# Kernel tuning notes

Hardware: AMD Instinct MI355X
Metric: run time of the kernel (lower is better)

## Reference

```python
import jax, jax.numpy as jnp
from jax import lax
import numpy as np

D_MODEL = 1024
BATCH = 8
SEQ = 4096
DEPTH = 2

CHUNK = 64
NORM_EPS = 1e-5

RWKV_HEAD_DIM = 64
RWKV_WIDTH = D_MODEL
RWKV_HEADS = RWKV_WIDTH // RWKV_HEAD_DIM
RWKV_DECAY_RANK = 64
RWKV_ICL_RANK = 64
RWKV_GATE_RANK = 160
RWKV_GN_EPS = 64e-5

HGRN_HEAD_DIM = 128
HGRN_WIDTH = D_MODEL
HGRN_HEADS = HGRN_WIDTH // HGRN_HEAD_DIM

SSM_WIDTH = 2 * D_MODEL
SSM_HEAD_DIM = 64
SSM_HEADS = SSM_WIDTH // SSM_HEAD_DIM
SSM_GROUPS = 4
SSM_HEADS_PER_GROUP = SSM_HEADS // SSM_GROUPS
SSM_STATE = 128
SSM_CONV_WIDTH = 4
SSM_CONV_DIM = SSM_WIDTH + 2 * SSM_GROUPS * SSM_STATE

N_BRANCHES = 3
FFN_HIDDEN = ((8 * D_MODEL + 3 * 256 - 1) // (3 * 256)) * 256

RWKV_COLS = 3 * RWKV_WIDTH + RWKV_DECAY_RANK + RWKV_ICL_RANK + RWKV_GATE_RANK
HGRN_COLS = 4 * HGRN_WIDTH
SSM_COLS = SSM_WIDTH + SSM_CONV_DIM + SSM_HEADS
GATE_COLS = N_BRANCHES * D_MODEL
OFF_HGRN = RWKV_COLS
OFF_SSM = OFF_HGRN + HGRN_COLS
OFF_GATE = OFF_SSM + SSM_COLS
IN_COLS = OFF_GATE + GATE_COLS


def rmsnorm(x, gain):
    xf = x.astype(jnp.float32)
    y = xf * lax.rsqrt(jnp.mean(xf * xf, axis=-1, keepdims=True) + NORM_EPS)
    return (y * gain.astype(jnp.float32)).astype(x.dtype)


def to_chunks(t):
    b, s = t.shape[:2]
    return jnp.swapaxes(t.reshape(b, s // CHUNK, CHUNK, *t.shape[2:]), 0, 1)


def from_chunks(t):
    n, b = t.shape[:2]
    return jnp.swapaxes(t, 0, 1).reshape(b, n * CHUNK, *t.shape[3:])


def causal_mask():
    return jnp.tril(jnp.ones((CHUNK, CHUNK), dtype=bool))


def rwkv7_mixer(u, mu, w0, w_up, a0, a_up, g_up, k_k, k_a, r_k, gn_w, gn_b):
    b, s, _ = u.shape
    f32 = jnp.float32
    hd = (RWKV_HEADS, RWKV_HEAD_DIM)
    u_prev = jnp.pad(u, ((0, 0), (1, 0), (0, 0)))[:, :-1]
    u = u + (u_prev - u) * mu
    bounds = np.cumsum([RWKV_WIDTH, RWKV_WIDTH, RWKV_WIDTH, RWKV_DECAY_RANK, RWKV_ICL_RANK]).tolist()
    r, k, v, xw, xa, xg = jnp.split(u, bounds, axis=-1)
    log_w = -jnp.exp(-jax.nn.softplus(-(w0 + jnp.tanh(xw) @ w_up)) - 0.5)
    a = jax.nn.sigmoid(a0 + xa @ a_up)
    g = jax.nn.sigmoid(xg) @ g_up
    heads = lambda t: t.astype(f32).reshape(b, s, *hd)
    r, k, v, a, log_w = heads(r), heads(k), heads(v), heads(a), heads(log_w)
    kk = k * k_k.astype(f32).reshape(hd)
    kk = kk / jnp.maximum(jnp.sqrt(jnp.sum(kk * kk, axis=-1, keepdims=True)), 1e-12)
    k = k * (1.0 + (a - 1.0) * k_a.astype(f32).reshape(hd))

    def step(state, inp):
        r_t, w_t, k_t, v_t, ka_t, kb_t = inp
        sa = jnp.einsum('bhvk,bhk->bhv', state, ka_t)
        state = (state * w_t[:, :, None, :] + sa[..., None] * kb_t[:, :, None, :]
                 + v_t[..., None] * k_t[:, :, None, :])
        return state, jnp.einsum('bhvk,bhk->bhv', state, r_t)

    xs = tuple(jnp.moveaxis(t, 1, 0) for t in (r, jnp.exp(log_w), k, v, -kk, kk * a))
    state0 = jnp.zeros((b, RWKV_HEADS, RWKV_HEAD_DIM, RWKV_HEAD_DIM), f32)
    _, o = lax.scan(step, state0, xs)
    o = jnp.moveaxis(o, 0, 1)
    mean = jnp.mean(o, axis=-1, keepdims=True)
    var = jnp.mean(jnp.square(o - mean), axis=-1, keepdims=True)
    o = (o - mean) * lax.rsqrt(var + RWKV_GN_EPS) * gn_w.astype(f32).reshape(hd) + gn_b.astype(f32).reshape(hd)
    o = o + jnp.sum(r * k * r_k.astype(f32), axis=-1, keepdims=True) * v
    return o.reshape(b, s, RWKV_WIDTH).astype(u.dtype) * g


def hgrn2_mixer(u, lb, gn_w):
    b, s, _ = u.shape
    f32 = jnp.float32
    hd = (HGRN_HEADS, HGRN_HEAD_DIM)
    q, f_pre, i, g = jnp.split(u, 4, axis=-1)
    heads = lambda t: t.astype(f32).reshape(b, s, *hd)
    lb = lb.astype(f32).reshape(hd)
    log_f = jnp.logaddexp(jnp.log(lb), jnp.log1p(-lb) + jax.nn.log_sigmoid(heads(f_pre)))
    k = -jnp.expm1(log_f)
    q = jax.nn.silu(heads(q))
    v = heads(i)
    mask = causal_mask()[None, :, :, None, None]

    def step(state, inp):
        q_c, k_c, v_c, lf_c = inp
        cum = jnp.cumsum(lf_c, axis=1)
        decay = jnp.exp(jnp.where(mask, cum[:, :, None] - cum[:, None, :], -jnp.inf))
        scores = jnp.einsum('bthd,btshd,bshd->bths', q_c, decay, k_c)
        o = (jnp.einsum('bths,bshv->bthv', scores, v_c)
             + jnp.einsum('bthd,bhdv->bthv', q_c * jnp.exp(cum), state))
        last = cum[:, -1]
        state = (jnp.exp(last)[..., None] * state
                 + jnp.einsum('bshd,bshv->bhdv', k_c * jnp.exp(last[:, None] - cum), v_c))
        return state, o

    state0 = jnp.zeros((b, HGRN_HEADS, HGRN_HEAD_DIM, HGRN_HEAD_DIM), f32)
    _, o = lax.scan(step, state0, tuple(to_chunks(t) for t in (q, k, v, log_f)))
    o = from_chunks(o)
    o = o * lax.rsqrt(jnp.mean(o * o, axis=-1, keepdims=True) + NORM_EPS) * gn_w.astype(f32).reshape(hd)
    return o.reshape(b, s, HGRN_WIDTH).astype(u.dtype) * jax.nn.sigmoid(g)


def mamba2_mixer(u, conv_w, conv_b, dt_bias, a_log, d_skip, gn_w):
    b, s, _ = u.shape
    f32 = jnp.float32
    gh = (SSM_GROUPS, SSM_HEADS_PER_GROUP)
    z, xbc, dt = jnp.split(u, [SSM_WIDTH, SSM_WIDTH + SSM_CONV_DIM], axis=-1)
    xpad = jnp.pad(xbc, ((0, 0), (SSM_CONV_WIDTH - 1, 0), (0, 0)))
    conv = conv_b + sum(xpad[:, j:j + s] * conv_w[:, j] for j in range(SSM_CONV_WIDTH))
    xbc = jax.nn.silu(conv)
    x, bm, cm = jnp.split(xbc, [SSM_WIDTH, SSM_WIDTH + SSM_GROUPS * SSM_STATE], axis=-1)
    x = x.astype(f32).reshape(b, s, *gh, SSM_HEAD_DIM)
    bm = bm.astype(f32).reshape(b, s, SSM_GROUPS, SSM_STATE)
    cm = cm.astype(f32).reshape(b, s, SSM_GROUPS, SSM_STATE)
    dt = jax.nn.softplus(dt.astype(f32) + dt_bias.astype(f32)).reshape(b, s, *gh)
    log_a = dt * (-jnp.exp(a_log.astype(f32))).reshape(gh)
    mask = causal_mask()[None, :, :, None, None]

    def step(state, inp):
        x_c, b_c, c_c, dt_c, la_c = inp
        cum = jnp.cumsum(la_c, axis=1)
        decay = jnp.exp(jnp.where(mask, cum[:, :, None] - cum[:, None, :], -jnp.inf))
        cb = jnp.einsum('btgn,bsgn->btsg', c_c, b_c)
        y = jnp.einsum('btsg,btsgh,bsgh,bsghp->btghp', cb, decay, dt_c, x_c)
        y = y + jnp.einsum('btgn,bghpn->btghp', c_c, state) * jnp.exp(cum)[..., None]
        last = cum[:, -1]
        w_s = jnp.exp(last[:, None] - cum) * dt_c
        state = (jnp.exp(last)[..., None, None] * state
                 + jnp.einsum('bsgn,bsgh,bsghp->bghpn', b_c, w_s, x_c))
        return state, y

    state0 = jnp.zeros((b, *gh, SSM_HEAD_DIM, SSM_STATE), f32)
    _, y = lax.scan(step, state0, tuple(to_chunks(t) for t in (x, bm, cm, dt, log_a)))
    y = from_chunks(y) + d_skip.astype(f32).reshape(*gh, 1) * x
    y = y.reshape(b, s, SSM_WIDTH) * jax.nn.silu(z.astype(f32))
    y = y.reshape(b, s, SSM_GROUPS, SSM_WIDTH // SSM_GROUPS)
    y = y * lax.rsqrt(jnp.mean(y * y, axis=-1, keepdims=True) + NORM_EPS)
    return (y.reshape(b, s, SSM_WIDTH) * gn_w.astype(f32)).astype(u.dtype)


def setup_inputs(seed: int = 0) -> dict:
    key = jax.random.key(seed)
    ks = iter(jax.random.split(key, 40))
    L, D = DEPTH, D_MODEL
    nrm = lambda shape, scale: scale * jax.random.normal(next(ks), shape, jnp.float32)
    unif = lambda shape, lo, hi: jax.random.uniform(next(ks), shape, jnp.float32, lo, hi)
    x = nrm((BATCH, SEQ, D), 1.0)
    norm_mix = 1.0 + nrm((L, D), 0.02)
    w_in = nrm((L, D, IN_COLS), D ** -0.5)
    rwkv_mu = unif((L, RWKV_COLS), 0.0, 1.0)
    rwkv_w0 = unif((L, RWKV_WIDTH), -4.0, 0.0)
    rwkv_w_up = nrm((L, RWKV_DECAY_RANK, RWKV_WIDTH), 0.5 * RWKV_DECAY_RANK ** -0.5)
    rwkv_a0 = nrm((L, RWKV_WIDTH), 0.5)
    rwkv_a_up = nrm((L, RWKV_ICL_RANK, RWKV_WIDTH), 0.5 * RWKV_ICL_RANK ** -0.5)
    rwkv_g_up = nrm((L, RWKV_GATE_RANK, RWKV_WIDTH), RWKV_GATE_RANK ** -0.5)
    rwkv_k_k = 0.85 + nrm((L, RWKV_WIDTH), 0.02)
    rwkv_k_a = 1.0 + nrm((L, RWKV_WIDTH), 0.02)
    rwkv_r_k = nrm((L, RWKV_HEADS, RWKV_HEAD_DIM), 0.1)
    rwkv_gn_w = 1.0 + nrm((L, RWKV_WIDTH), 0.02)
    rwkv_gn_b = nrm((L, RWKV_WIDTH), 0.02)
    hgrn_lb_logits = nrm((L, HGRN_WIDTH), 0.5)
    hgrn_gn_w = 1.0 + nrm((L, HGRN_WIDTH), 0.02)
    ssm_conv_w = nrm((L, SSM_CONV_DIM, SSM_CONV_WIDTH), SSM_CONV_WIDTH ** -0.5)
    ssm_conv_b = nrm((L, SSM_CONV_DIM), 0.02)
    dt0 = jnp.exp(unif((L, SSM_HEADS), float(np.log(1e-3)), float(np.log(1e-1))))
    ssm_dt_bias = dt0 + jnp.log(-jnp.expm1(-dt0))
    ssm_a_log = jnp.log(unif((L, SSM_HEADS), 1.0, 16.0))
    ssm_d = 1.0 + nrm((L, SSM_HEADS), 0.1)
    ssm_gn_w = 1.0 + nrm((L, SSM_WIDTH), 0.02)
    w_branch = jnp.concatenate([nrm((L, RWKV_WIDTH, D), RWKV_WIDTH ** -0.5),
                                nrm((L, HGRN_WIDTH, D), HGRN_WIDTH ** -0.5),
                                nrm((L, SSM_WIDTH, D), SSM_WIDTH ** -0.5)], axis=1)
    w_out = nrm((L, D, D), D ** -0.5)
    norm_ffn = 1.0 + nrm((L, D), 0.02)
    w_ffn_in = nrm((L, D, 2 * FFN_HIDDEN), D ** -0.5)
    w_ffn_out = nrm((L, FFN_HIDDEN, D), FFN_HIDDEN ** -0.5)
    norm_final = 1.0 + nrm((D,), 0.02)
    return {'x': x, 'norm_mix': norm_mix, 'w_in': w_in,
            'rwkv_mu': rwkv_mu, 'rwkv_w0': rwkv_w0, 'rwkv_w_up': rwkv_w_up, 'rwkv_a0': rwkv_a0,
            'rwkv_a_up': rwkv_a_up, 'rwkv_g_up': rwkv_g_up, 'rwkv_k_k': rwkv_k_k, 'rwkv_k_a': rwkv_k_a,
            'rwkv_r_k': rwkv_r_k, 'rwkv_gn_w': rwkv_gn_w, 'rwkv_gn_b': rwkv_gn_b,
            'hgrn_lb_logits': hgrn_lb_logits, 'hgrn_gn_w': hgrn_gn_w,
            'ssm_conv_w': ssm_conv_w, 'ssm_conv_b': ssm_conv_b, 'ssm_dt_bias': ssm_dt_bias,
            'ssm_a_log': ssm_a_log, 'ssm_d': ssm_d, 'ssm_gn_w': ssm_gn_w,
            'w_branch': w_branch, 'w_out': w_out, 'norm_ffn': norm_ffn,
            'w_ffn_in': w_ffn_in, 'w_ffn_out': w_ffn_out, 'norm_final': norm_final}

# ... rest of the reference not shown
```

## Files before the change

kernel.hip:

```cpp
#include <hip/hip_runtime.h>
#include <hip/hip_cooperative_groups.h>
#include <stdint.h>
#include <stdio.h>
namespace cg = cooperative_groups;

typedef unsigned short u16;
using bf16x8 = __attribute__((ext_vector_type(8))) short;
using f32x4  = __attribute__((ext_vector_type(4))) float;
using u32x4 = __attribute__((ext_vector_type(4))) unsigned int;
using u32x2 = __attribute__((ext_vector_type(2))) unsigned int;

#define DM 1024
#define SEQ 4096
#define TTOK 32768
#define SL 512
#define NSEG 8
#define RS 4096
#define NTHR 256
#ifndef SCANPROBE
#define SCANPROBE 0
#endif

constexpr size_t al(size_t x) { return (x + 255) & ~(size_t)255; }
constexpr size_t WIN = 0;
// ... 28 lines not shown
constexpr size_t O_PK = al(O_PR + (size_t)RS * 1024 * 2);
constexpr size_t O_PV = al(O_PK + (size_t)RS * 1024 * 2);
constexpr size_t O_PKA = al(O_PV + (size_t)RS * 1024 * 2);
constexpr size_t O_PKB = al(O_PKA + (size_t)RS * 1024 * 2);
constexpr size_t O_BONUS = al(O_PKB + (size_t)RS * 1024 * 2);
constexpr size_t O_SO = al(O_BONUS + (size_t)RS * 16 * 4);
constexpr size_t O_Y = al(O_SO + (size_t)RS * 4096 * 4);
constexpr size_t O_MERGED = al(O_Y + (size_t)RS * 4096 * 2);
constexpr size_t O_STRW = al(O_MERGED + (size_t)RS * 1024 * 2);
constexpr size_t O_STHG = al(O_STRW + (size_t)128 * 64 * 64 * 4);
constexpr size_t O_STSS = al(O_STHG + (size_t)64 * 128 * 128 * 4);
constexpr size_t O_END = al(O_STSS + (size_t)256 * 64 * 128 * 4);
constexpr size_t O_H2 = O_H;
constexpr size_t O_HID = al(O_H2 + (size_t)TTOK * 1024 * 2);
constexpr size_t O_END2 = al(O_HID + (size_t)TTOK * 2816 * 2);
constexpr size_t O_HK = O_END;
constexpr size_t O_GATES2 = al(O_HK + (size_t)RS * 1024 * 2);
constexpr size_t O_BAR = al(O_GATES2 + (size_t)RS * 3072 * 2);
static_assert(O_BAR + 16384 <= (size_t)536870912, "ws overflow");
static_assert(O_END2 <= (size_t)536870912, "ws overflow2");

#define LAS __attribute__((address_space(3)))
struct Params { const float* in[28]; float* out; char* ws; };
typedef const __attribute__((address_space(4))) Params* PP;

enum { PH_WCONV = 0, PH_NORM1, PH_INPROJ, PH_ELEM, PH_LORA, PH_RPREP, PH_SCAN, PH_POST, PH_MERGE, PH_OUT,
       PH_NORM2, PH_FFI, PH_FFO, PH_FINAL };

__device__ __forceinline__ float bf2f(u16 u) { return __uint_as_float(((unsigned)u) << 16); }
__device__ __forceinline__ u16 f2bf(float f) { unsigned u = __float_as_uint(f); u += 0x7fffu + ((u >> 16) & 1u); return (u16)(u >> 16); }
__device__ __forceinline__ float sigm(float x) { return 1.f / (1.f + __expf(-x)); }
__device__ __forceinline__ float wave_sum(float x) {
#pragma unroll
  for (int o = 32; o; o >>= 1) x += __shfl_xor(x, o);
  return x;
}
__device__ __forceinline__ f32x4 cvt4(u32x2 v) {
  f32x4 r; r.x = __uint_as_float(v.x << 16); r.y = __uint_as_float(v.x & 0xffff0000u);
  r.z = __uint_as_float(v.y << 16); r.w = __uint_as_float(v.y & 0xffff0000u); return r;
}
template <int CTRL> __device__ __forceinline__ float dppf(float x) {
  return __int_as_float(__builtin_amdgcn_update_dpp(0, __float_as_int(x), CTRL, 0xF, 0xF, true));
}
__device__ __forceinline__ float red16(float x) {
  x += dppf<0xB1>(x); x += dppf<0x4E>(x); x += dppf<0x141>(x); x += dppf<0x140>(x); return x;
}
__device__ __forceinline__ unsigned pk2(float a, float b) { return (unsigned)f2bf(a) | ((unsigned)f2bf(b) << 16); }
__device__ __forceinline__ u32x2 pack4(float a, float b, float c, float d) {
  u32x2 r; r.x = (unsigned)f2bf(a) | ((unsigned)f2bf(b) << 16); r.y = (unsigned)f2bf(c) | ((unsigned)f2bf(d) << 16); return r;
}
__device__ __forceinline__ f32x4 f4z() { return (f32x4){0.f, 0.f, 0.f, 0.f}; }
__device__ __forceinline__ f32x4 sigm4(f32x4 x) { f32x4 r; r[0] = sigm(x[0]); r[1] = sigm(x[1]); r[2] = sigm(x[2]); r[3] = sigm(x[3]); return r; }
__device__ __forceinline__ u32x2 pack4v(f32x4 x) { return pack4(x[0], x[1], x[2], x[3]); }
__device__ __forceinline__ float red4(float x) { x += dppf<0xB1>(x); x += dppf<0x4E>(x); return x; }
__device__ __forceinline__ float red8(float x) {
  x += dppf<0xB1>(x); x += dppf<0x4E>(x); x += dppf<0x141>(x); return x;
}

__device__ __forceinline__ int tidx() { int t = threadIdx.x; asm volatile("" : "+v"(t)); return t; }
__device__ __forceinline__ int remap_col(int kind, int n, int nsrc) {
  if (kind == 0) return n < nsrc ? n : -1;
  if (kind == 1) {
    if (n < 3456) return n < 3360 ? n : -1;
    if (n < 7552) return 3360 + (n - 3456);
    if (n < 12800) { int c = n - 7552; return c < 5152 ? 7456 + c : -1; }
    return 12608 + (n - 12800);
  }
  int blk = n >> 5, w = n & 31;
  return w < 16 ? blk * 16 + w : 2816 + blk * 16 + (w - 16);
}
__device__ __forceinline__ void tconv(const float* __restrict__ src, int K, int Nsrc, u16* __restrict__ dst, int Kpad, int Npad,
                      int kind, int bid, int nb, char* smem) {
  float(*tile)[65] = (float(*)[65])smem;
  const int tn = Npad >> 6, tk = Kpad >> 6, tid = tidx();
  for (int t = bid; t < tn * tk; t += nb) {
    const int n0 = (t % tn) << 6, k0 = (t / tn) << 6;
    const int nn = tid & 63, c = remap_col(kind, n0 + nn, Nsrc);
#pragma unroll
    for (int i = 0; i < 16; i++) {
      int kk = (tid >> 6) + 4 * i, k = k0 + kk;
      tile[kk][nn] = (k < K && c >= 0) ? src[(size_t)k * Nsrc + c] : 0.f;
    }
    __syncthreads();
#pragma unroll
    for (int i = 0; i < 16; i++) {
      int n2 = (tid >> 6) + 4 * i, kk = tid & 63;
      dst[(size_t)(n0 + n2) * Kpad + k0 + kk] = f2bf(tile[kk][n2]);
    }
    __syncthreads();
  }
}
__device__ __forceinline__ void ph_wconv(PP p, int bid, int nb, char* smem) {
  for (int l = 0; l < 2; l++) {
    u16* W = (u16*)(p->ws + O_W) + (size_t)l * W_LAYER;
    tconv(p->in[2] + (size_t)l * 1024 * 15680, 1024, 15680, W + WIN, 1024, 15872, 1, bid, nb, smem);
    tconv(p->in[5] + (size_t)l * 64 * 1024, 64, 1024, W + WWUP, 64, 1024, 0, bid, nb, smem);
    tconv(p->in[7] + (size_t)l * 64 * 1024, 64, 1024, W + WAUP, 64, 1024, 0, bid, nb, smem);
    tconv(p->in[8] + (size_t)l * 160 * 1024, 160, 1024, W + WGUP, 192, 1024, 0, bid, nb, smem);
    tconv(p->in[22] + (size_t)l * 4096 * 1024, 4096, 1024, W + WBR, 4096, 1024, 0, bid, nb, smem);
    tconv(p->in[23] + (size_t)l * 1024 * 1024, 1024, 1024, W + WOUT, 1024, 1024, 0, bid, nb, smem);
    tconv(p->in[25] + (size_t)l * 1024 * 5632, 1024, 5632, W + WFFI, 1024, 5632, 2, bid, nb, smem);
    tconv(p->in[26] + (size_t)l * 2816 * 1024, 2816, 1024, W + WFFO, 2816, 1024, 0, bid, nb, smem);
  }
}

__device__ __forceinline__ void rmsnorm_rows(const float* __restrict__ xs, const float* __restrict__ gain, u16* dst, float* dstf,
                             int nrows, int mode, int seg, int bid, int nb) {
  const int lane = tidx() & 63, wv = tidx() >> 6;
  for (int r = bid * 4 + wv; r < nrows; r += nb * 4) {
    size_t srow = (mode == 0) ? ((size_t)(r >> 9) * SEQ + seg * SL + (r & 511)) : (size_t)r;
    const float4* xp = (const float4*)(xs + srow * DM);
    float4 v[4]; float ss = 0.f;
#pragma unroll
    for (int i = 0; i < 4; i++) { v[i] = xp[lane + 64 * i]; ss += v[i].x * v[i].x + v[i].y * v[i].y + v[i].z * v[i].z + v[i].w * v[i].w; }
    ss = wave_sum(ss);
    float rstd = rsqrtf(ss * (1.f / DM) + 1e-5f);
#pragma unroll
    for (int i = 0; i < 4; i++) {
      float4 g = ((const float4*)gain)[lane + 64 * i];
      float a = v[i].x * rstd * g.x, b = v[i].y * rstd * g.y, c = v[i].z * rstd * g.z, d = v[i].w * rstd * g.w;
      if (mode == 2) { float4 o; o.x = a; o.y = b; o.z = c; o.w = d; ((float4*)(dstf + (size_t)r * DM))[lane + 64 * i] = o; }
      else { uint2 o; o.x = (unsigned)f2bf(a) | ((unsigned)f2bf(b) << 16); o.y = (unsigned)f2bf(c) | ((unsigned)f2bf(d) << 16);
             ((uint2*)(dst + (size_t)r * DM))[lane + 64 * i] = o; }
    }
  }
}

#define WAIT_V(n) asm volatile("s_waitcnt vmcnt(%0)" ::"n"(n) : "memory")
#define WAIT_L(n) asm volatile("s_waitcnt lgkmcnt(%0)" ::"n"(n) : "memory")
#define RAW_BARRIER() do { WAIT_L(0); __builtin_amdgcn_s_barrier(); } while (0)
template <int MI>
__device__ __forceinline__ void gemm_kloop(const u16* __restrict__ A, int lda, const u16* __restrict__ B, int ldb, int nkt,
                                           f32x4 (&acc)[MI][4], char* smem) {
  constexpr int NA = MI / 2, ABYTES = MI * 32 * 64, STB = ABYTES + 8192, NST = (MI == 4) ? 4 : 3, LPT = NA + 2;
  const int tid = tidx(), lane = tid & 63, wave = tid >> 6, wm = wave >> 1, wn = wave & 1;
  const int wu = __builtin_amdgcn_readfirstlane(wave);
  const u16* ga[NA]; const u16* gb[2];
#pragma unroll
  for (int i = 0; i < NA; i++) {
    const int r = (wu * NA + i) * 16 + (lane >> 2), kc = (lane & 3) ^ ((r >> 2) & 3);
    ga[i] = A + (size_t)r * lda + kc * 8;
  }
#pragma unroll
  for (int i = 0; i < 2; i++) {
    const int r = (wu * 2 + i) * 16 + (lane >> 2), kc = (lane & 3) ^ ((r >> 2) & 3);
    gb[i] = B + (size_t)r * ldb + kc * 8;
  }
  LAS char* sm = (LAS char*)smem;
#define GSTAGE(st_, kt_) { \
    _Pragma("unroll") for (int i = 0; i < NA; i++) \
      __builtin_amdgcn_global_load_lds((const unsigned*)(ga[i] + (kt_) * 32), (LAS unsigned*)(sm + (st_) * STB + (wu * NA + i) * 1024), 16, 0, 0); \
    _Pragma("unroll") for (int i = 0; i < 2; i++) \
      __builtin_amdgcn_global_load_lds((const unsigned*)(gb[i] + (kt_) * 32), (LAS unsigned*)(sm + (st_) * STB + ABYTES + (wu * 2 + i) * 1024), 16, 0, 0); }
  __syncthreads();
#pragma unroll
  for (int s0 = 0; s0 < NST - 1; s0++) if (s0 < nkt) GSTAGE(s0, s0)
  const int frow = lane & 15, fg = lane >> 4;
  const int fo = (frow * 4 + (fg ^ ((frow >> 2) & 3))) * 16;
  const int offA = (wm * MI * 16) * 64 + fo, offB = ABYTES + (wn * 64) * 64 + fo;
  int st = 0;
#pragma unroll 1
  for (int kt = 0; kt < nkt; kt++) {
    if (NST == 4) { if (kt + 2 < nkt) WAIT_V(2 * LPT); else if (kt + 1 < nkt) WAIT_V(LPT); else WAIT_V(0); }
    else { if (kt + 1 < nkt) WAIT_V(LPT); else WAIT_V(0); }
    RAW_BARRIER();
    if (kt + NST - 1 < nkt) { const int sn = (st + NST - 1 >= NST) ? st - 1 : st + NST - 1; GSTAGE(sn, kt + NST - 1) }
    const LAS char* sp = sm + st * STB;
    bf16x8 af[MI], bfr[4];
#pragma unroll
    for (int i = 0; i < MI; i++) af[i] = *(const LAS bf16x8*)(sp + offA + i * 1024);
#pragma unroll
    for (int i = 0; i < 4; i++) bfr[i] = *(const LAS bf16x8*)(sp + offB + i * 1024);
    __builtin_amdgcn_s_setprio(1);
#pragma unroll
    for (int i = 0; i < MI; i++)
#pragma unroll
      for (int j = 0; j < 4; j++) acc[i][j] = __builtin_amdgcn_mfma_f32_16x16x32_bf16(bfr[j], af[i], acc[i][j], 0, 0, 0);
    __builtin_amdgcn_s_setprio(0);
    st = (st + 1 == NST) ? 0 : st + 1;
  }
  RAW_BARRIER();
}
#define ACC_ZERO(acc) { _Pragma("unroll") for (int i = 0; i < (int)(sizeof(acc) / sizeof(acc[0])); i++) _Pragma("unroll") for (int j = 0; j < 4; j++) acc[i][j] = (f32x4){0.f, 0.f, 0.f, 0.f}; }
#define EPI_LOOP(BODY) { constexpr int MI_ = (int)(sizeof(acc) / sizeof(acc[0])); const int lane_ = tidx() & 63, wave_ = tidx() >> 6, wm_ = wave_ >> 1, wn_ = wave_ & 1; \
  _Pragma("unroll") for (int i = 0; i < MI_; i++) { _Pragma("unroll") for (int j = 0; j < 4; j++) { \
    const int row = m0 + wm_ * (MI_ * 16) + i * 16 + (lane_ & 15); const int col = n0 + wn_ * 64 + j * 16 + (lane_ >> 4) * 4; const f32x4 v = acc[i][j]; BODY } \
    asm volatile("" ::: "memory"); } }
#define EPI_LOOP2(LOAD, STORE) { constexpr int MI_ = (int)(sizeof(acc) / sizeof(acc[0])); const int lane_ = tidx() & 63, wave_ = tidx() >> 6, wm_ = wave_ >> 1, wn_ = wave_ & 1; \
  _Pragma("unroll") for (int i = 0; i < MI_; i++) { f32x4 l0[4], l1[4]; \
    _Pragma("unroll") for (int j = 0; j < 4; j++) { \
      const int row = m0 + wm_ * (MI_ * 16) + i * 16 + (lane_ & 15); const int col = n0 + wn_ * 64 + j * 16 + (lane_ >> 4) * 4; LOAD } \
    asm volatile("" ::: "memory"); \
    _Pragma("unroll") for (int j = 0; j < 4; j++) { \
      const int row = m0 + wm_ * (MI_ * 16) + i * 16 + (lane_ & 15); const int col = n0 + wn_ * 64 + j * 16 + (lane_ >> 4) * 4; const f32x4 v = acc[i][j]; STORE } \
    asm volatile("" ::: "memory"); } }
#define COLJ(j) (n0 + ((tidx() >> 6) & 1) * 64 + (j) * 16 + ((tidx() & 63) >> 4) * 4)
__device__ __forceinline__ void ph_inproj(PP p, int layer, int seg, int bid, int nb, char* smem) {
  const u16* W = (const u16*)(p->ws + O_W) + (size_t)layer * W_LAYER + WIN;
  const u16* H = (const u16*)(p->ws + O_H);
  u16* urw = (u16*)(p->ws + O_URW); u16* hq = (u16*)(p->ws + O_HQ); u16* hv = (u16*)(p->ws + O_HV); u16* hg = (u16*)(p->ws + O_HG);
  float* hw = (float*)(p->ws + O_HW); u16* hk = (u16*)(p->ws + O_HK); u16* sz = (u16*)(p->ws + O_SZ); u16* sxbc = (u16*)(p->ws + O_SXBC);
  float* sdt = (float*)(p->ws + O_SDT); u16* gates = (u16*)(p->ws + ((seg & 1) ? O_GATES2 : O_GATES));
  const float* lbl = p->in[14];
  const float* dtb = p->in[18] + layer * 32;
  for (int t = bid; t < 16 * 124; t += nb) {
    const int m0 = (t & 15) * 256, n0 = (t >> 4) * 128;
    f32x4 acc[8][4]; ACC_ZERO(acc);
    gemm_kloop(H + (size_t)m0 * 1024, 1024, W + (size_t)n0 * 1024, 1024, 32, acc, smem);
    if (n0 < 3456) {
      EPI_LOOP({ if (col < 3360) *(u32x2*)(urw + ((size_t)((row >> 9) * 513 + 1 + (row & 511))) * 3456 + col) = pack4v(v); })
    } else if (n0 < 7552) {
      const int which = (n0 - 3456) >> 10;
      if (which == 0) { EPI_LOOP({ int cc = (col - 3456) & 1023; *(u32x2*)(hq + (size_t)row * 1024 + cc) = pack4v(v * sigm4(v)); }) }
      else if (which == 1) {
        f32x4 lbj[4];
#pragma unroll
        for (int j = 0; j < 4; j++) {
          int cc = (COLJ(j) - 3456) & 1023;
          f32x4 l0 = *(const f32x4*)(lbl + cc), l1 = *(const f32x4*)(lbl + 1024 + cc);
#pragma unroll
          for (int e = 0; e < 4; e++) lbj[j][e] = layer == 0 ? 0.f : 1.f / (1.f + __expf(l0[e] - l1[e]));
        }
        EPI_LOOP({ int cc = (col - 3456) & 1023; const f32x4 lb = lbj[j];
                   f32x4 sg = sigm4(v); f32x4 w = lb + (1.f - lb) * sg; f32x4 lf;
                   lf[0] = fmaxf(__logf(w[0]), -60.f); lf[1] = fmaxf(__logf(w[1]), -60.f); lf[2] = fmaxf(__logf(w[2]), -60.f); lf[3] = fmaxf(__logf(w[3]), -60.f);
                   *(f32x4*)(hw + (size_t)row * 1024 + cc) = lf;
                   *(u32x2*)(hk + (size_t)row * 1024 + cc) = pack4v((1.f - lb) * (1.f - sg)); })
      } else if (which == 2) { EPI_LOOP({ int cc = (col - 3456) & 1023; *(u32x2*)(hv + (size_t)row * 1024 + cc) = pack4v(v); }) }
      else { EPI_LOOP({ int cc = (col - 3456) & 1023; *(u32x2*)(hg + (size_t)row * 1024 + cc) = pack4v(sigm4(v)); }) }
    } else if (n0 < 12800) {
      const int c0 = n0 - 7552;
      if (c0 < 2048) { EPI_LOOP({ int c = col - 7552; *(u32x2*)(sz + (size_t)row * 2048 + c) = pack4v(v * sigm4(v)); }) }
      else if (c0 < 5120) { EPI_LOOP({ int c = col - 7552 - 2048; *(u32x2*)(sxbc + ((size_t)((row >> 9) * 515 + 3 + (row & 511))) * 3072 + c) = pack4v(v); }) }
      else {
        f32x4 dbj[4];
#pragma unroll
        for (int j = 0; j < 4; j++) { int c = COLJ(j) - 7552 - 5120; dbj[j] = c < 32 ? *(const f32x4*)(dtb + c) : (f32x4){0.f, 0.f, 0.f, 0.f}; }
        EPI_LOOP({ int c = col - 7552 - 5120; if (c < 32) { f32x4 xx = v + dbj[j]; f32x4 o;
                   o[0] = xx[0] > 20.f ? xx[0] : log1pf(__expf(xx[0])); o[1] = xx[1] > 20.f ? xx[1] : log1pf(__expf(xx[1]));
                   o[2] = xx[2] > 20.f ? xx[2] : log1pf(__expf(xx[2])); o[3] = xx[3] > 20.f ? xx[3] : log1pf(__expf(xx[3]));
                   *(f32x4*)(sdt + (size_t)row * 32 + c) = o; } })
      }
    } else {
      EPI_LOOP({ int c = col - 12800; *(u32x2*)(gates + (size_t)row * 3072 + c) = pack4v(sigm4(v)); })
    }
  }
}

__device__ __forceinline__ void ph_elem(PP p, int layer, int seg, int bid, int nb) {
  const u16* urw = (const u16*)(p->ws + O_URW);
  const float* mu = p->in[3] + layer * 3360;
  u16* law = (u16*)(p->ws + O_LAW); u16* laa = (u16*)(p->ws + O_LAA); u16* lag = (u16*)(p->ws + O_LAG);
  const int gt = bid * NTHR + tidx(), gs = nb * NTHR;
#pragma unroll 1
  for (int idx = gt; idx < RS * 80; idx += gs) {
    const int r = idx / 80, gq = idx - r * 80;
    if (gq >= 72) { u32x2 z; z.x = 0; z.y = 0; *(u32x2*)(lag + (size_t)r * 192 + 160 + (gq - 72) * 4) = z; continue; }
    const int col = 3072 + gq * 4;
    const size_t ro = (size_t)((r >> 9) * 513 + 1 + (r & 511)) * 3456;
    f32x4 cur = cvt4(*(const u32x2*)(urw + ro + col)), prv = cvt4(*(const u32x2*)(urw + ro - 3456 + col));
    f32x4 m4 = *(const f32x4*)(mu + col);
    f32x4 val = cur + (prv - cur) * m4;
    if (gq < 16) *(u32x2*)(law + (size_t)r * 64 + gq * 4) = pack4(tanhf(val[0]), tanhf(val[1]), tanhf(val[2]), tanhf(val[3]));
    else if (gq < 32) *(u32x2*)(laa + (size_t)r * 64 + (gq - 16) * 4) = pack4(val[0], val[1], val[2], val[3]);
    else *(u32x2*)(lag + (size_t)r * 192 + (gq - 32) * 4) = pack4(sigm(val[0]), sigm(val[1]), sigm(val[2]), sigm(val[3]));
  }
  const u16* sxbc = (const u16*)(p->ws + O_SXBC); u16* sx2 = (u16*)(p->ws + O_SX2);
  const float* cw = p->in[16] + (size_t)layer * 3072 * 4; const float* cb = p->in[17] + layer * 3072;
#pragma unroll 1
  for (int idx = gt; idx < (RS / 4) * 384; idx += gs) {
    const int rb = idx / 384, cg = idx - rb * 384, r = rb * 4, ch = cg * 8;
    const size_t ro = (size_t)((r >> 9) * 515 + (r & 511)) * 3072 + ch;
    u32x4 xin[7];
#pragma unroll
    for (int j = 0; j < 7; j++) xin[j] = *(const u32x4*)(sxbc + ro + (size_t)j * 3072);
    f32x4 w4[8];
#pragma unroll
    for (int c = 0; c < 8; c++) w4[c] = *(const f32x4*)(cw + (size_t)(ch + c) * 4);
    f32x4 b0 = *(const f32x4*)(cb + ch), b1 = *(const f32x4*)(cb + ch + 4);
#pragma unroll
    for (int rr = 0; rr < 4; rr++) {
      float o[8];
#pragma unroll
      for (int c = 0; c < 8; c++) {
        float acc = c < 4 ? b0[c] : b1[c - 4];
#pragma unroll
        for (int j = 0; j < 4; j++) {
          const unsigned wd = xin[rr + j][c >> 1];
          const float xv = (c & 1) ? __uint_as_float(wd & 0xffff0000u) : __uint_as_float(wd << 16);
          acc = fmaf(xv, w4[c][j], acc);
        }
        o[c] = acc * sigm(acc);
      }
      u32x4 ov; ov.x = pk2(o[0], o[1]); ov.y = pk2(o[2], o[3]); ov.z = pk2(o[4], o[5]); ov.w = pk2(o[6], o[7]);
      *(u32x4*)(sx2 + (size_t)(r + rr) * 3072 + ch) = ov;
    }
  }
}

__device__ __forceinline__ void ph_lora(PP p, int layer, int bid, int nb, char* smem) {
  const u16* W = (const u16*)(p->ws + O_W) + (size_t)layer * W_LAYER;
  float* rww = (float*)(p->ws + O_RWW); u16* rwa = (u16*)(p->ws + O_RWA); u16* rwg = (u16*)(p->ws + O_RWG);
  const float* w0 = p->in[4] + layer * 1024; const float* a0 = p->in[6] + layer * 1024;
  for (int t = bid; t < 3 * 256; t += nb) {
    const int job = t >> 8, tt = t & 255, m0 = (tt & 31) * 128, n0 = (tt >> 5) * 128;
    f32x4 acc[4][4]; ACC_ZERO(acc);
    if (job == 0) {
      gemm_kloop((const u16*)(p->ws + O_LAW) + (size_t)m0 * 64, 64, W + WWUP + (size_t)n0 * 64, 64, 2, acc, smem);
      f32x4 pj[4];
#pragma unroll
      for (int j = 0; j < 4; j++) pj[j] = *(const f32x4*)(w0 + COLJ(j));
      EPI_LOOP({ f32x4 sg = sigm4(pj[j] + v); f32x4 o; o[0] = __expf(-0.60653066f * sg[0]); o[1] = __expf(-0.60653066f * sg[1]); o[2] = __expf(-0.60653066f * sg[2]); o[3] = __expf(-0.60653066f * sg[3]);
                 *(f32x4*)(rww + (size_t)row * 1024 + col) = o; })
    } else if (job == 1) {
      gemm_kloop((const u16*)(p->ws + O_LAA) + (size_t)m0 * 64, 64, W + WAUP + (size_t)n0 * 64, 64, 2, acc, smem);
      f32x4 pj[4];
#pragma unroll
      for (int j = 0; j < 4; j++) pj[j] = *(const f32x4*)(a0 + COLJ(j));
      EPI_LOOP({ *(u32x2*)(rwa + (size_t)row * 1024 + col) = pack4v(sigm4(pj[j] + v)); })
    } else {
      gemm_kloop((const u16*)(p->ws + O_LAG) + (size_t)m0 * 192, 192, W + WGUP + (size_t)n0 * 192, 192, 6, acc, smem);
      EPI_LOOP({ *(u32x2*)(rwg + (size_t)row * 1024 + col) = pack4v(v); })
    }
  }
}

__device__ __forceinline__ void ph_rprep(PP p, int layer, int bid, int nb) {
  const u16* urw = (const u16*)(p->ws + O_URW); const u16* rwa = (const u16*)(p->ws + O_RWA);
  u16* pr = (u16*)(p->ws + O_PR); u16* pk = (u16*)(p->ws + O_PK); u16* pv = (u16*)(p->ws + O_PV);
  u16* pka = (u16*)(p->ws + O_PKA); u16* pkb = (u16*)(p->ws + O_PKB); float* bonus = (float*)(p->ws + O_BONUS);
  const float* mu = p->in[3] + layer * 3360; const float* kk_ = p->in[9] + layer * 1024; const float* ka_ = p->in[10] + layer * 1024;
  const float* rk_ = p->in[11] + layer * 1024;
// ... 230 lines not shown
#pragma unroll
      for (int j = 0; j < 4; j++) { VT[(vg * 8 + 2 * j) * KHLD + s] = (u16)(vv[j] & 0xffffu); VT[(vg * 8 + 2 * j + 1) * KHLD + s] = (u16)(vv[j] >> 16); }
    }
    __syncthreads();
#pragma unroll
    for (int dt2 = 0; dt2 < 2; dt2++) {
      const int d0 = (2 * w + dt2) * 16 + 4 * g;
      f32x4 e4 = (f32x4){1.f, 1.f, 1.f, 1.f};
      if (!SSM) e4 = *(const f32x4*)(em + d0);
#pragma unroll
      for (int vt = 0; vt < 2; vt++) {
        f32x4 sv = accS[dt2][vt] * e4;
        u32x2 pk; pk.x = pk2(sv[0], sv[1]); pk.y = pk2(sv[2], sv[3]);
        *(u32x2*)(ST + (16 * vt + c) * QLD + d0) = pk;
      }
    }
    if (!SSM) {
      const int d = tid & 127, half = tid >> 7;
      const float t0 = cum[d], t1 = cum[128 + d];
      rc63 = t1;
      if (half == 0) gam[d] = __expf(t0 + t1);
#pragma unroll
      for (int i = 0; i < 32; i++) KH[d * KHLD + half * 32 + i] = f2bf(kf[i] * __expf(rc63 - rc[i]));
    }
    if (SSM) {
      const int s = tid & 63, ng = tid >> 6;
      const float sc = __expf(cum[63] - cum[s]) * dts[s];
#pragma unroll
      for (int i = 0; i < 4; i++) {
        u32x4 kk = *(const u32x4*)(KT + s * QLD + ng * 32 + i * 8);
#pragma unroll
        for (int j = 0; j < 4; j++) {
          const int n = ng * 32 + i * 8 + 2 * j;
          KH[n * KHLD + s] = f2bf(__uint_as_float(kk[j] << 16) * sc);
          KH[(n + 1) * KHLD + s] = f2bf(__uint_as_float(kk[j] & 0xffff0000u) * sc);
        }
      }
    }
    __syncthreads();
    if (ch + 1 < SL / 64) CH_PREFETCH(ch + 1)
    {
      const int t = 16 * w + c;
      bf16x8 bq[4];
#pragma unroll
      for (int ks = 0; ks < 4; ks++) bq[ks] = *(const bf16x8*)(QT + t * QLD + ks * 32 + g * 8);
      f32x4 accp[4];
#pragma unroll
      for (int st = 0; st < 4; st++) {
        accp[st] = (f32x4){0.f, 0.f, 0.f, 0.f};
        if (st <= w) {
#pragma unroll
          for (int ks = 0; ks < 4; ks++) {
            bf16x8 ak = *(const bf16x8*)(KT + (16 * st + c) * QLD + ks * 32 + g * 8);
            accp[st] = __builtin_amdgcn_mfma_f32_16x16x32_bf16(ak, bq[ks], accp[st], 0, 0, 0);
          }
        }
      }
      float cumt = 0.f;
      if (SSM) cumt = cum[t];
#pragma unroll
      for (int st = 0; st < 4; st++)
#pragma unroll
        for (int r = 0; r < 4; r++) {
          const int s = 16 * st + 4 * g + r;
          float v = accp[st][r];
          if (SSM) v *= __expf(fminf(cumt - cum[s], 0.f)) * dts[s];
          accp[st][r] = (s <= t) ? v : 0.f;
        }
      bf16x8 bp[2];
#pragma unroll
      for (int a2 = 0; a2 < 2; a2++)
#pragma unroll
        for (int j = 0; j < 4; j++) { bp[a2][j] = (short)f2bf(accp[2 * a2][j]); bp[a2][4 + j] = (short)f2bf(accp[2 * a2 + 1][j]); }
      f32x4 acco[2], acco2[2];
#pragma unroll
      for (int vt = 0; vt < 2; vt++) {
        acco[vt] = (f32x4){0.f, 0.f, 0.f, 0.f}; acco2[vt] = (f32x4){0.f, 0.f, 0.f, 0.f};
#pragma unroll
        for (int a2 = 0; a2 < 2; a2++) {
          if (2 * a2 <= w) {
            const u16* vp = VT + (16 * vt + c) * KHLD + 32 * a2 + 4 * g;
            u32x2 lo = *(const u32x2*)vp, hi = *(const u32x2*)(vp + 16);
            u32x4 cmb; cmb.x = lo.x; cmb.y = lo.y; cmb.z = hi.x; cmb.w = hi.y;
            bf16x8 av = __builtin_bit_cast(bf16x8, cmb);
            acco[vt] = __builtin_amdgcn_mfma_f32_16x16x32_bf16(av, bp[a2], acco[vt], 0, 0, 0);
          }
        }
#pragma unroll
        for (int ks = 0; ks < 4; ks++) {
          bf16x8 as = *(const bf16x8*)(ST + (16 * vt + c) * QLD + ks * 32 + g * 8);
          if (SSM) acco2[vt] = __builtin_amdgcn_mfma_f32_16x16x32_bf16(as, bq[ks], acco2[vt], 0, 0, 0);
          else acco[vt] = __builtin_amdgcn_mfma_f32_16x16x32_bf16(as, bq[ks], acco[vt], 0, 0, 0);
        }
        f32x4 ov = acco[vt];
        if (SSM) ov += __expf(cumt) * acco2[vt];
        *(f32x4*)(a.o + (size_t)(r0 + t) * 4096 + 16 * vt + 4 * g) = ov;
      }
#pragma unroll
      for (int dt2 = 0; dt2 < 2; dt2++) {
        const int d0 = (2 * w + dt2) * 16;
        f32x4 gm;
        if (SSM) { float gs = __expf(cum[63]); gm = (f32x4){gs, gs, gs, gs}; }
        else gm = *(const f32x4*)(gam + d0 + 4 * g);
#pragma unroll
        for (int vt = 0; vt < 2; vt++) accS[dt2][vt] *= gm;
#pragma unroll
        for (int a2 = 0; a2 < 2; a2++) {
          bf16x8 ak = *(const bf16x8*)(KH + (d0 + c) * KHLD + 32 * a2 + 8 * g);
#pragma unroll
          for (int vt = 0; vt < 2; vt++) {
            bf16x8 bv = *(const bf16x8*)(VT + (16 * vt + c) * KHLD + 32 * a2 + 8 * g);
            accS[dt2][vt] = __builtin_amdgcn_mfma_f32_16x16x32_bf16(ak, bv, accS[dt2][vt], 0, 0, 0);
          }
        }
      }
    }
    __syncthreads();
  }
  if (save)
#pragma unroll
  for (int i = 0; i < 2; i++)
#pragma unroll
    for (int j = 0; j < 2; j++) *(f32x4*)(a.state + (size_t)((i * 2 + j) * 256 + tid) * 4) = accS[i][j];
}

__device__ __forceinline__ void chunk_dispatch(PP p, int layer, int ct, bool first, bool save, char* smem) {
  float* so = (float*)(p->ws + O_SO);
  ChunkArgs a;
  if (ct < 256) {
    const int vs = ct & 3, h = (ct >> 2) & 7, b = ct >> 5;
    const size_t ro = (size_t)b * SL * 1024 + h * 128;
    a.q = (const u16*)(p->ws + O_HQ) + ro; a.k = (const u16*)(p->ws + O_HK) + ro; a.v = (const u16*)(p->ws + O_HV) + ro + vs * 32;
    a.lf = (const float*)(p->ws + O_HW) + ro; a.o = so + (size_t)b * SL * 4096 + 1024 + h * 128 + vs * 32;
    a.state = (float*)(p->ws + O_STHG) + (size_t)ct * 4096; a.ld = 1024; a.ldlf = 1024; a.expA = 0.f;
    chunk_task<false>(a, first, save, smem);
  } else {
    const int t2 = ct - 256, vs = t2 & 1, hd = (t2 >> 1) & 31, b = t2 >> 6, g = hd >> 3;
    const u16* x2 = (const u16*)(p->ws + O_SX2) + (size_t)b * SL * 3072;
    a.q = x2 + 2560 + g * 128; a.k = x2 + 2048 + g * 128; a.v = x2 + hd * 64 + vs * 32;
    a.lf = (const float*)(p->ws + O_SDT) + (size_t)b * SL * 32 + hd; a.o = so + (size_t)b * SL * 4096 + 2048 + hd * 64 + vs * 32;
    a.state = (float*)(p->ws + O_STSS) + (size_t)t2 * 4096; a.ld = 3072; a.ldlf = 32; a.expA = __expf(p->in[19][layer * 32 + hd]);
    chunk_task<true>(a, first, save, smem);
  }
}
__device__ __forceinline__ void rwkv_dispatch(PP p, int task, bool first, bool save, char* smem) {
  float* so = (float*)(p->ws + O_SO);
  ScanArgs a;
  const int h = task & 15, b = task >> 4;
  const size_t ro = (size_t)b * SL * 1024 + h * 64;
  a.pr = (const u16*)(p->ws + O_PR) + ro; a.pk = (const u16*)(p->ws + O_PK) + ro; a.pka = (const u16*)(p->ws + O_PKA) + ro; a.pkb = (const u16*)(p->ws + O_PKB) + ro;
  a.pv = (const u16*)(p->ws + O_PV) + ro; a.pw = (const float*)(p->ws + O_RWW) + ro; a.pvs = nullptr;
  a.po = so + (size_t)b * SL * 4096 + h * 64; a.state = (float*)(p->ws + O_STRW) + (size_t)(b * 16 + h) * 4096;
  a.sr = a.sk = a.sab = a.sv = a.sw = 1024; a.svs = 0; a.so = 4096;
  scan_task<64, true, false, false, 4>(a, first, save, smem);
}
template <int BR> __device__ __forceinline__ void merge_tile(PP p, int layer, int seg, int t, char* smem);
__device__ __forceinline__ void merge_item(PP p, int layer, int seg, int t, char* smem);
__device__ __forceinline__ void ph_scan(PP p, int layer, int seg, int bid, int nb, char* smem, volatile LAS unsigned* bw) {
  const bool first = (seg == 0);
  unsigned* ctr = (unsigned*)(p->ws + O_BAR) + 3520;
  const unsigned base = (unsigned)(layer * NSEG + seg) * (unsigned)(1024 + nb);
  if (bid < 128) { rwkv_dispatch(p, bid, first, true, smem); __syncthreads(); }
#pragma unroll 1
  for (;;) {
    if (tidx() == 0) *bw = __hip_atomic_fetch_add(ctr, 1u, __ATOMIC_RELAXED, __HIP_MEMORY_SCOPE_AGENT);
    __syncthreads();
    const unsigned it = *bw - base;
    __syncthreads();
    if (it >= 1024u) break;
    if (it < 256u) { if (seg > 0) merge_item(p, layer, seg - 1, (int)it, smem); }
    else chunk_dispatch(p, layer, (int)it - 256, first, true, smem);
    __syncthreads();
  }
}

__device__ __forceinline__ void ph_post(PP p, int layer, int bid, int nb) {
  const float* so = (const float*)(p->ws + O_SO); u16* y = (u16*)(p->ws + O_Y);
  const int lane = tidx() & 63, wv = tidx() >> 6;
  {
    u16* urw = (u16*)(p->ws + O_URW);
    const int gt = bid * NTHR + tidx(), gs = nb * NTHR;
    for (int idx = gt; idx < 8 * 3456; idx += gs) { int b = idx / 3456, c = idx - b * 3456; urw[(size_t)(b * 513) * 3456 + c] = urw[(size_t)(b * 513 + 512) * 3456 + c]; }
  }
  const u16* pv = (const u16*)(p->ws + O_PV); const u16* rwg = (const u16*)(p->ws + O_RWG); const float* bonus = (const float*)(p->ws + O_BONUS);
  const float* gnw = p->in[12] + layer * 1024; const float* gnb = p->in[13] + layer * 1024;
  const u16* hg = (const u16*)(p->ws + O_HG); const float* hgn = p->in[15] + layer * 1024;
  const u16* sx2 = (const u16*)(p->ws + O_SX2); const u16* sz = (const u16*)(p->ws + O_SZ);
  const float* dsk = p->in[20] + layer * 32; const float* sgn = p->in[21] + layer * 2048;
#pragma unroll 1
  for (int task = bid * 4 + wv; task < RS * 12; task += nb * 4) {
    const int r = task / 12, s = task - r * 12;
    if (s < 4) {
      const int col = s * 256 + lane * 4;
      f32x4 o = *(const f32x4*)(so + (size_t)r * 4096 + col);
      const float mean = red16(o[0] + o[1] + o[2] + o[3]) * (1.f / 64.f);
      f32x4 d = o - mean;
      const float var = red16(d[0] * d[0] + d[1] * d[1] + d[2] * d[2] + d[3] * d[3]) * (1.f / 64.f);
      f32x4 on = d * rsqrtf(var + 64e-5f) * *(const f32x4*)(gnw + col) + *(const f32x4*)(gnb + col);
      on += bonus[r * 16 + (col >> 6)] * cvt4(*(const u32x2*)(pv + (size_t)r * 1024 + col));
      on *= cvt4(*(const u32x2*)(rwg + (size_t)r * 1024 + col));
      *(u32x2*)(y + (size_t)r * 4096 + col) = pack4(on[0], on[1], on[2], on[3]);
    } else if (s < 8) {
      const int c = (s - 4) * 256 + lane * 4;
      f32x4 o = *(const f32x4*)(so + (size_t)r * 4096 + 1024 + c);
      float ss = red16(o[0] * o[0] + o[1] * o[1] + o[2] * o[2] + o[3] * o[3]);
      ss += __shfl_xor(ss, 16);
      const float rstd = rsqrtf(ss * (1.f / 128.f) + 1e-5f);
      f32x4 on = o * rstd * *(const f32x4*)(hgn + c) * cvt4(*(const u32x2*)(hg + (size_t)r * 1024 + c));
      *(u32x2*)(y + (size_t)r * 4096 + 1024 + c) = pack4(on[0], on[1], on[2], on[3]);
    } else {
      const int g = s - 8, ch = g * 512 + lane * 8;
      f32x4 o0 = *(const f32x4*)(so + (size_t)r * 4096 + 2048 + ch), o1 = *(const f32x4*)(so + (size_t)r * 4096 + 2048 + ch + 4);
      u32x4 xr = *(const u32x4*)(sx2 + (size_t)r * 3072 + ch), zr = *(const u32x4*)(sz + (size_t)r * 2048 + ch);
      u32x2 t0; t0.x = xr.x; t0.y = xr.y; u32x2 t1; t1.x = xr.z; t1.y = xr.w;
      u32x2 z0; z0.x = zr.x; z0.y = zr.y; u32x2 z1; z1.x = zr.z; z1.y = zr.w;
      const float dk = dsk[ch >> 6];
      f32x4 y0 = (o0 + dk * cvt4(t0)) * cvt4(z0), y1 = (o1 + dk * cvt4(t1)) * cvt4(z1);
      float ss = y0[0] * y0[0] + y0[1] * y0[1] + y0[2] * y0[2] + y0[3] * y0[3] + y1[0] * y1[0] + y1[1] * y1[1] + y1[2] * y1[2] + y1[3] * y1[3];
      ss = red16(ss); ss += __shfl_xor(ss, 16); ss += __shfl_xor(ss, 32);
      const float rstd = rsqrtf(ss * (1.f / 512.f) + 1e-5f);
      y0 = y0 * rstd * *(const f32x4*)(sgn + ch); y1 = y1 * rstd * *(const f32x4*)(sgn + ch + 4);
      u32x4 ov; ov.x = pk2(y0[0], y0[1]); ov.y = pk2(y0[2], y0[3]); ov.z = pk2(y1[0], y1[1]); ov.w = pk2(y1[2], y1[3]);
      *(u32x4*)(y + (size_t)r * 4096 + 2048 + ch) = ov;
    }
  }
}

#define MT_ROW(row) ((size_t)(((row) >> 9) * 515 + 3 + ((row) & 511)) * 1536)
template <int BR>
__device__ __forceinline__ void merge_tile(PP p, int layer, int seg, int t, char* smem) {
  const u16* W = (const u16*)(p->ws + O_W) + (size_t)layer * W_LAYER + WBR;
  const u16* Y = (const u16*)(p->ws + O_Y); const u16* gp = (const u16*)(p->ws + ((seg & 1) ? O_GATES2 : O_GATES)) + BR * 1024; u16* mg = (u16*)(p->ws + O_MERGED);
  float* mt = (float*)(p->ws + O_SXBC);
  constexpr int k0 = BR * 1024, nkt = BR == 2 ? 64 : 32;
  const int m0 = (t & 31) * 128, n0 = (t >> 5) * 128;
  f32x4 acc[4][4]; ACC_ZERO(acc);
  gemm_kloop(Y + (size_t)m0 * 4096 + k0, 4096, W + (size_t)n0 * 4096 + k0, 4096, nkt, acc, smem);
  EPI_LOOP2({ l0[j] = cvt4(*(const u32x2*)(gp + (size_t)row * 3072 + col)); if (BR > 0) l1[j] = *(const f32x4*)(mt + MT_ROW(row) + col); else l1[j] = f4z(); },
            { const f32x4 gsum = l1[j] + l0[j] * v; if (BR < 2) *(f32x4*)(mt + MT_ROW(row) + col) = gsum; else *(u32x2*)(mg + (size_t)row * 1024 + col) = pack4v(gsum); })
}
__device__ __forceinline__ void merge_item(PP p, int layer, int seg, int t, char* smem) {
  merge_tile<0>(p, layer, seg, t, smem);
  merge_tile<1>(p, layer, seg, t, smem);
  merge_tile<2>(p, layer, seg, t, smem);
}
__device__ __forceinline__ void ph_merge(PP p, int layer, int seg, int bid, int nb, char* smem) {
#pragma unroll 1
  for (int t = bid; t < 256; t += nb) merge_item(p, layer, seg, t, smem);
}
__device__ __forceinline__ void ph_out(PP p, int layer, int seg, int bid, int nb, char* smem) {
  const u16* W = (const u16*)(p->ws + O_W) + (size_t)layer * W_LAYER + WOUT;
  const u16* mg = (const u16*)(p->ws + O_MERGED);
  const float* xs = layer == 0 ? p->in[0] : p->out;
  for (int t = bid; t < 256; t += nb) {
    const int m0 = (t & 31) * 128, n0 = (t >> 5) * 128;
    f32x4 acc[4][4]; ACC_ZERO(acc);
    gemm_kloop(mg + (size_t)m0 * 1024, 1024, W + (size_t)n0 * 1024, 1024, 32, acc, smem);
    EPI_LOOP2({ size_t gr = (size_t)(row >> 9) * SEQ + seg * SL + (row & 511); l0[j] = *(const f32x4*)(xs + gr * 1024 + col); },
              { size_t gr = (size_t)(row >> 9) * SEQ + seg * SL + (row & 511); *(f32x4*)(p->out + gr * 1024 + col) = l0[j] + v; })
  }
}
__device__ __forceinline__ void ph_ffi(PP p, int layer, int bid, int nb, char* smem) {
  const u16* W = (const u16*)(p->ws + O_W) + (size_t)layer * W_LAYER + WFFI;
  const u16* H2 = (const u16*)(p->ws + O_H2); u16* hid = (u16*)(p->ws + O_HID);
  for (int t = bid; t < 128 * 44; t += nb) {
    const int m0 = (t & 127) * 256, n0 = (t >> 7) * 128;
    f32x4 acc[8][4]; ACC_ZERO(acc);
    gemm_kloop(H2 + (size_t)m0 * 1024, 1024, W + (size_t)n0 * 1024, 1024, 32, acc, smem);
    const int lane = tidx() & 63, wave = tidx() >> 6, wm = wave >> 1, wn = wave & 1;
#pragma unroll
    for (int i = 0; i < 8; i++)
#pragma unroll
      for (int j = 0; j < 4; j += 2) {
        const int row = m0 + wm * 128 + i * 16 + (lane & 15);
        const int ng = n0 + wn * 64 + j * 16 + (lane >> 4) * 4;
        const int hc = (ng >> 5) * 16 + (ng & 15);
        const f32x4 g = acc[i][j], u = acc[i][j + 1];
        *(u32x2*)(hid + (size_t)row * 2816 + hc) = pack4v(g * sigm4(g) * u);
      }
  }
}
__device__ __forceinline__ void ph_ffo(PP p, int layer, int bid, int nb, char* smem) {
  const u16* W = (const u16*)(p->ws + O_W) + (size_t)layer * W_LAYER + WFFO;
  const u16* hid = (const u16*)(p->ws + O_HID);
  for (int t = bid; t < 128 * 8; t += nb) {
    const int m0 = (t & 127) * 256, n0 = (t >> 7) * 128;
    f32x4 acc[8][4]; ACC_ZERO(acc);
    gemm_kloop(hid + (size_t)m0 * 2816, 2816, W + (size_t)n0 * 2816, 2816, 88, acc, smem);
    float* outp = p->out;
    EPI_LOOP2({ l0[j] = *(const f32x4*)(outp + (size_t)row * 1024 + col); }, { *(f32x4*)(outp + (size_t)row * 1024 + col) = l0[j] + v; })
  }
}

__device__ __forceinline__ void ph_norm1(PP p, int layer, int seg, int bid, int nb) {
  if (seg == 0) {
    u16* urw = (u16*)(p->ws + O_URW); u16* sxbc = (u16*)(p->ws + O_SXBC);
    const int gt = bid * NTHR + tidx(), gs = nb * NTHR;
    for (int idx = gt; idx < 8 * 3456; idx += gs) { int b = idx / 3456, c = idx - b * 3456; urw[(size_t)(b * 513) * 3456 + c] = 0; }
    for (int idx = gt; idx < 8 * 9216; idx += gs) { int b = idx / 9216, c = idx - b * 9216; sxbc[(size_t)(b * 515) * 3072 + c] = 0; }
  }
  rmsnorm_rows(layer == 0 ? p->in[0] : p->out, p->in[1] + layer * 1024, (u16*)(p->ws + O_H), nullptr, RS, 0, seg, bid, nb);
}

#define XB_TMO      128
#define XB_XCNT(j)  (256  + 64 * (j))
#define XB_XSUB(j)  (1280 + 64 * (j))
#define XB_XGEN(j)  (2304 + 64 * (j))
// ... 135 lines not shown
```

Before: 11.00 ms.

## Software-pipeline GEMM LDS fragment reads with double-buffered A registers and deeper prefetch

```diff
diff --git a/kernel.hip b/kernel.hip
--- a/kernel.hip
+++ b/kernel.hip
@@ -204,32 +204,46 @@
       __builtin_amdgcn_global_load_lds((const unsigned*)(ga[i] + (kt_) * 32), (LAS unsigned*)(sm + (st_) * STB + (wu * NA + i) * 1024), 16, 0, 0); \
     _Pragma("unroll") for (int i = 0; i < 2; i++) \
       __builtin_amdgcn_global_load_lds((const unsigned*)(gb[i] + (kt_) * 32), (LAS unsigned*)(sm + (st_) * STB + ABYTES + (wu * 2 + i) * 1024), 16, 0, 0); }
+#define WAIT_TILES(n_) { if ((n_) >= 3) WAIT_V(3 * LPT); else if ((n_) == 2) WAIT_V(2 * LPT); else if ((n_) == 1) WAIT_V(LPT); else WAIT_V(0); }
+#define LDS_RD128(dst_, addr_) asm volatile("ds_read_b128 %0, %1" : "=v"(dst_) : "v"(addr_) : "memory")
+#define RD_A(fa_, st_) { const unsigned ab_ = sbase + (st_) * STB + offA; \
+    _Pragma("unroll") for (int i = 0; i < MI; i++) LDS_RD128(fa_[i], ab_ + i * 1024); }
+#define RD_B(fb_, st_) { const unsigned bb_ = sbase + (st_) * STB + offB; \
+    _Pragma("unroll") for (int i = 0; i < 4; i++) LDS_RD128(fb_[i], bb_ + i * 1024); }
+#define DO_MFMA(fa_, fb_) { __builtin_amdgcn_s_setprio(1); \
+    _Pragma("unroll") for (int i = 0; i < MI; i++) _Pragma("unroll") for (int j = 0; j < 4; j++) \
+      acc[i][j] = __builtin_amdgcn_mfma_f32_16x16x32_bf16(__builtin_bit_cast(bf16x8, fb_[j]), __builtin_bit_cast(bf16x8, fa_[i]), acc[i][j], 0, 0, 0); \
+    __builtin_amdgcn_s_setprio(0); }
+#define KSTEP(fca_, fna_, kt_) { \
+    RD_B(fb, st) \
+    if ((kt_) + 1 < nkt) { \
+      { const int rem_ = nkt - 2 - (kt_); WAIT_TILES(rem_ < NST - 2 ? rem_ : NST - 2) } \
+      RAW_BARRIER(); \
+      __builtin_amdgcn_sched_barrier(0); \
+      if ((kt_) + NST < nkt) GSTAGE(st, (kt_) + NST) \
+      st = (st + 1 == NST) ? 0 : st + 1; \
+      RD_A(fna_, st) \
+    } else { \
+      WAIT_L(0); __builtin_amdgcn_sched_barrier(0); \
+    } \
+    DO_MFMA(fca_, fb) }
   __syncthreads();
 #pragma unroll
-  for (int s0 = 0; s0 < NST - 1; s0++) if (s0 < nkt) GSTAGE(s0, s0)
+  for (int s0 = 0; s0 < NST; s0++) if (s0 < nkt) GSTAGE(s0, s0)
   const int frow = lane & 15, fg = lane >> 4;
   const int fo = (frow * 4 + (fg ^ ((frow >> 2) & 3))) * 16;
   const int offA = (wm * MI * 16) * 64 + fo, offB = ABYTES + (wn * 64) * 64 + fo;
   int st = 0;
+  const unsigned sbase = (unsigned)(unsigned long)sm;
+  u32x4 fa0[MI], fa1[MI], fb[4];
+  { const int rem_ = nkt - 1; WAIT_TILES(rem_ < NST - 1 ? rem_ : NST - 1) }
+  RAW_BARRIER();
+  __builtin_amdgcn_sched_barrier(0);
+  RD_A(fa0, 0)
 #pragma unroll 1
-  for (int kt = 0; kt < nkt; kt++) {
-    if (NST == 4) { if (kt + 2 < nkt) WAIT_V(2 * LPT); else if (kt + 1 < nkt) WAIT_V(LPT); else WAIT_V(0); }
-    else { if (kt + 1 < nkt) WAIT_V(LPT); else WAIT_V(0); }
-    RAW_BARRIER();
-    if (kt + NST - 1 < nkt) { const int sn = (st + NST - 1 >= NST) ? st - 1 : st + NST - 1; GSTAGE(sn, kt + NST - 1) }
-    const LAS char* sp = sm + st * STB;
-    bf16x8 af[MI], bfr[4];
-#pragma unroll
-    for (int i = 0; i < MI; i++) af[i] = *(const LAS bf16x8*)(sp + offA + i * 1024);
-#pragma unroll
-    for (int i = 0; i < 4; i++) bfr[i] = *(const LAS bf16x8*)(sp + offB + i * 1024);
-    __builtin_amdgcn_s_setprio(1);
-#pragma unroll
-    for (int i = 0; i < MI; i++)
-#pragma unroll
-      for (int j = 0; j < 4; j++) acc[i][j] = __builtin_amdgcn_mfma_f32_16x16x32_bf16(bfr[j], af[i], acc[i][j], 0, 0, 0);
-    __builtin_amdgcn_s_setprio(0);
-    st = (st + 1 == NST) ? 0 : st + 1;
+  for (int kt = 0; kt < nkt; kt += 2) {
+    KSTEP(fa0, fa1, kt)
+    KSTEP(fa1, fa0, kt + 1)
   }
   RAW_BARRIER();
 }
@@ -766,7 +780,9 @@
   a.pv = (const u16*)(p->ws + O_PV) + ro; a.pw = (const float*)(p->ws + O_RWW) + ro; a.pvs = nullptr;
   a.po = so + (size_t)b * SL * 4096 + h * 64; a.state = (float*)(p->ws + O_STRW) + (size_t)(b * 16 + h) * 4096;
   a.sr = a.sk = a.sab = a.sv = a.sw = 1024; a.svs = 0; a.so = 4096;
+  __builtin_amdgcn_s_setprio(3);
   scan_task<64, true, false, false, 4>(a, first, save, smem);
+  __builtin_amdgcn_s_setprio(0);
 }
 template <int BR> __device__ __forceinline__ void merge_tile(PP p, int layer, int seg, int t, char* smem);
 __device__ __forceinline__ void merge_item(PP p, int layer, int seg, int t, char* smem);
```

Measured after the change: 10.95 ms. Within noise of the previous version (-0.5%).
